# Kernel tuning notes

Measured on AMD Instinct MI355X. Metric: run time of the kernel, lower is better.

## Reference

```python
"""Hybrid chunk-causal streaming-encoder trunk, DEPTH layers over all SEQ positions.

Even layers: parallel head groups of (A) multi-scale causal pooling mixer and (B) short gated
convolution mixer sharing one combined input projection and one output projection.
Odd layers: (C) gated linear attention (GLA, chunked form with a low-rank data-dependent gate).
Every layer: pre-RMSNorm token mixer + residual, pre-RMSNorm gated ConvFFN + residual.
Final RMSNorm.

Inputs: x (BATCH, SEQ, D_MODEL) float32 plus per-layer parameters (stacked by layer type).
Output: (BATCH, SEQ, D_MODEL).
"""
import jax, jax.numpy as jnp
from jax import lax

D_MODEL = 1024
BATCH = 8
SEQ = 4096
DEPTH = 2

CHUNK = 64
N_EVEN = (DEPTH + 1) // 2
N_ODD = DEPTH // 2
EPS = 1e-6

POOL_WINDOWS = (2, 4, 8, 16)
POOL_GROUP = D_MODEL // 8
POOL_WIDTH = POOL_GROUP * len(POOL_WINDOWS)
SC_WIDTH = D_MODEL // 2
CONV_WIDTH = 3
AB_IN = POOL_WIDTH + 3 * SC_WIDTH
AB_OUT = POOL_WIDTH + SC_WIDTH
GLA_HEADS = 4
GLA_DK = D_MODEL // 2
GLA_DV = D_MODEL
GLA_HK = GLA_DK // GLA_HEADS
GLA_HV = GLA_DV // GLA_HEADS
GLA_RANK = 16
GLA_TAU = 16.0
GLA_IN = 2 * GLA_DK + 2 * GLA_DV + GLA_RANK
D_FF = 2816


def rmsnorm(x, g):
    xf = x.astype(jnp.float32)
    y = xf * lax.rsqrt(jnp.mean(xf * xf, axis=-1, keepdims=True) + EPS)
    return (y * g.astype(jnp.float32)).astype(x.dtype)


def causal_dwconv(u, w, b):
    """Depthwise causal conv over positions. u (B,S,C), w (K,C) with w[K-1] on the current frame."""
    k = w.shape[0]
    s = u.shape[1]
    up = jnp.pad(u, ((0, 0), (k - 1, 0), (0, 0)))
    y = b
    for i in range(k):
        y = y + up[:, i:i + s] * w[i]
    return y


def pool_mixer(u, w, b, scale):
    """u (B,S,POOL_WIDTH): group g takes trailing mean over POOL_WINDOWS[g] frames minus the frame,
    then a per-group linear map and a per-channel scale."""
    bsz, s, _ = u.shape
    t = jnp.arange(1, s + 1, dtype=jnp.float32)[None, :, None]
    uf = u.astype(jnp.float32)
    outs = []
    for gi, win in enumerate(POOL_WINDOWS):
        ug = uf[..., gi * POOL_GROUP:(gi + 1) * POOL_GROUP]
        c = jnp.cumsum(ug, axis=1)
        c_lag = jnp.pad(c, ((0, 0), (win, 0), (0, 0)))[:, :s]
        mean = (c - c_lag) / jnp.minimum(t, float(win))
        outs.append(mean - ug)
    p = jnp.stack(outs, axis=2).astype(u.dtype)
    y = jnp.einsum('bsgc,gcd->bsgd', p, w).reshape(bsz, s, POOL_WIDTH) + b
    return y * scale


def gla_mixer(h, w_g2, b_g, norm_g):
    """h (B,S,GLA_IN) from the combined projection. Returns gated, normed GLA output (B,S,GLA_DV)."""
    bsz, s, _ = h.shape
    f32 = jnp.float32
    q, k, v, r, gl = jnp.split(h, [GLA_DK, 2 * GLA_DK, 2 * GLA_DK + GLA_DV, 2 * GLA_DK + 2 * GLA_DV], axis=-1)
    g = jax.nn.log_sigmoid((gl @ w_g2 + b_g).astype(f32)) / GLA_TAU
    n = s // CHUNK

    def heads(t, hd):
        return t.astype(f32).reshape(bsz, n, CHUNK, GLA_HEADS, hd).transpose(0, 3, 1, 2, 4)

    q = heads(q, GLA_HK) * (GLA_HK ** -0.5)
    k = heads(k, GLA_HK)
    v = heads(v, GLA_HV)
    bcum = jnp.cumsum(heads(g, GLA_HK), axis=3)
    b_last = bcum[:, :, :, -1:]
    q_in = q * jnp.exp(bcum)
    k_in = k * jnp.exp(-bcum)
    mask = jnp.tril(jnp.ones((CHUNK, CHUNK), dtype=bool))
    att = jnp.where(mask, jnp.einsum('bhnlk,bhnmk->bhnlm', q_in, k_in), 0.0)
    o_intra = jnp.einsum('bhnlm,bhnmv->bhnlv', att, v)
    kv = jnp.einsum('bhnlk,bhnlv->bhnkv', k * jnp.exp(b_last - bcum), v)
    decay = jnp.exp(b_last[:, :, :, 0])

    def step(state, inp):
        kv_n, d_n = inp
        return d_n[..., None] * state + kv_n, state

    init = jnp.zeros((bsz, GLA_HEADS, GLA_HK, GLA_HV), f32)
    _, states = lax.scan(step, init, (jnp.moveaxis(kv, 2, 0), jnp.moveaxis(decay, 2, 0)))
    states = jnp.moveaxis(states, 0, 2)
    o = o_intra + jnp.einsum('bhnlk,bhnkv->bhnlv', q_in, states)
    o = o.transpose(0, 2, 3, 1, 4).reshape(bsz, s, GLA_HEADS, GLA_HV)
    o = o * lax.rsqrt(jnp.mean(o * o, axis=-1, keepdims=True) + EPS) * norm_g.astype(f32)
    o = o.reshape(bsz, s, GLA_DV) * jax.nn.silu(r.astype(f32))
    return o.astype(h.dtype)


def conv_ffn(h, w_up, conv_w, conv_b, w_down):
    u, v = jnp.split(h @ w_up, 2, axis=-1)
    u = causal_dwconv(u, conv_w, conv_b)
    return (jax.nn.gelu(u, approximate=False) * v) @ w_down


def setup_inputs(seed: int = 0) -> dict:
    key = jax.random.key(seed)
    ks = jax.random.split(key, 24)
    nrm = jax.random.normal
    f = jnp.float32
    return {
        "x": nrm(ks[0], (BATCH, SEQ, D_MODEL), f),
        "mix_norm": 1.0 + 0.02 * nrm(ks[1], (DEPTH, D_MODEL), f),
        "ffn_norm": 1.0 + 0.02 * nrm(ks[2], (DEPTH, D_MODEL), f),
        "ab_w_in": nrm(ks[3], (N_EVEN, D_MODEL, AB_IN), f) * D_MODEL ** -0.5,
        "pool_w": nrm(ks[4], (N_EVEN, len(POOL_WINDOWS), POOL_GROUP, POOL_GROUP), f) * POOL_GROUP ** -0.5,
        "pool_b": 0.02 * nrm(ks[5], (N_EVEN, POOL_WIDTH), f),
        "pool_scale": 1.0 + 0.02 * nrm(ks[6], (N_EVEN, POOL_WIDTH), f),
        "sc_conv_w": nrm(ks[7], (N_EVEN, CONV_WIDTH, SC_WIDTH), f) * CONV_WIDTH ** -0.5,
        "sc_conv_b": 0.02 * nrm(ks[8], (N_EVEN, SC_WIDTH), f),
        "ab_w_out": nrm(ks[9], (N_EVEN, AB_OUT, D_MODEL), f) * AB_OUT ** -0.5,
        "gla_w_in": nrm(ks[10], (N_ODD, D_MODEL, GLA_IN), f) * D_MODEL ** -0.5,
        "gla_w_g2": nrm(ks[11], (N_ODD, GLA_RANK, GLA_DK), f) * GLA_RANK ** -0.5,
        "gla_b_g": 0.1 * nrm(ks[12], (N_ODD, GLA_DK), f),
        "gla_norm": 1.0 + 0.02 * nrm(ks[13], (N_ODD, GLA_HV), f),
        "gla_w_out": nrm(ks[14], (N_ODD, GLA_DV, D_MODEL), f) * GLA_DV ** -0.5,
        "ffn_w_up": nrm(ks[15], (DEPTH, D_MODEL, 2 * D_FF), f) * D_MODEL ** -0.5,
        "ffn_conv_w": nrm(ks[16], (DEPTH, CONV_WIDTH, D_FF), f) * CONV_WIDTH ** -0.5,
        "ffn_conv_b": 0.02 * nrm(ks[17], (DEPTH, D_FF), f),
        "ffn_w_down": nrm(ks[18], (DEPTH, D_FF, D_MODEL), f) * D_FF ** -0.5,
        "final_norm": 1.0 + 0.02 * nrm(ks[19], (D_MODEL,), f),
    }


def reference(x, mix_norm, ffn_norm, ab_w_in, pool_w, pool_b, pool_scale, sc_conv_w, sc_conv_b,
              ab_w_out, gla_w_in, gla_w_g2, gla_b_g, gla_norm, gla_w_out, ffn_w_up, ffn_conv_w,
              ffn_conv_b, ffn_w_down, final_norm):
    for l in range(DEPTH):
        hn = rmsnorm(x, mix_norm[l])
        i = l // 2
        if l % 2 == 0:
            h = hn @ ab_w_in[i]
            pu, sb, sc, sx = jnp.split(h, [POOL_WIDTH, POOL_WIDTH + SC_WIDTH, POOL_WIDTH + 2 * SC_WIDTH], axis=-1)
            ya = pool_mixer(pu, pool_w[i], pool_b[i], pool_scale[i])
            yb = sb * causal_dwconv(sc * sx, sc_conv_w[i], sc_conv_b[i])
            y = jnp.concatenate([ya, yb], axis=-1) @ ab_w_out[i]
        else:
            y = gla_mixer(hn @ gla_w_in[i], gla_w_g2[i], gla_b_g[i], gla_norm[i]) @ gla_w_out[i]
        x = x + y
        x = x + conv_ffn(rmsnorm(x, ffn_norm[l]), ffn_w_up[l], ffn_conv_w[l], ffn_conv_b[l], ffn_w_down[l])
    return rmsnorm(x, final_norm)
```

## Files before the change

### kernel.hip

```cpp
#include <hip/hip_runtime.h>
#include <hip/hip_cooperative_groups.h>
#include <cstdio>
#include <cstdint>
namespace cg = cooperative_groups;
__device__ __forceinline__ int fresh_tid() { int t = threadIdx.x; asm volatile("" : "+v"(t)); return t; }
namespace pg8 {
#define PG8_LAS __attribute__((address_space(3)))
typedef unsigned short bf16_t;
typedef short bf16x8 __attribute__((ext_vector_type(8)));
typedef float f32x4 __attribute__((ext_vector_type(4)));
typedef unsigned u32x4 __attribute__((ext_vector_type(4)));
constexpr int BM = 256, BK = 64, HALF = 128, HTB = HALF * BK * 2  , STAGE_BYTES = 8 * HTB, NXCD = 8, WGM = 8;

__host__ __device__ __forceinline__ int lds_byte(int r, int c) { const int st = (r >> 4) * 2 + (c >> 5), rr = r & 15, cc = c & 31, ob = rr * 64 + cc * 2; return st * 1024 + (ob ^ (((ob >> 9) & 1) << 5)); }
__host__ __device__ __forceinline__ void stage_rc(int b, int& R, int& C) { const int st = b / 1024, sb = b % 1024, swz = sb ^ (((sb >> 9) & 1) << 5); R = (st >> 1) * 16 + swz / 64; C = (st & 1) * 32 + (swz % 64) / 2; }
__host__ __device__ __forceinline__ int perm32(int rho) { const int n = rho >> 4, i = rho & 15; return 8 * (i >> 2) + 4 * n + (i & 3); }

struct Unit { int pm, pn; };
struct Gemm { const bf16_t* A; const bf16_t* Bt; int M, N, K; };

struct StaticOrder {
    int nM, nN, nwg, G, c;
    __host__ __device__ void init(int M, int N, int G_, int c_) { nM = M / BM; nN = N / BM; nwg = nM * nN; G = G_; c = c_; }
    __host__ __device__ bool next(int i, Unit& u) const {
// ... 298 lines not shown
        }
    }
};
}
#define LAS __attribute__((address_space(3)))
typedef unsigned short bf16;
typedef unsigned v4u __attribute__((ext_vector_type(4)));
typedef unsigned v2u __attribute__((ext_vector_type(2)));
typedef float f32x4 __attribute__((ext_vector_type(4)));
typedef float f32x2 __attribute__((ext_vector_type(2)));
typedef short bf16x8 __attribute__((ext_vector_type(8)));
constexpr int NWAVES = 8, NTHR = 512;
constexpr int BATCH = 8, SEQ = 4096, D = 1024, M = BATCH * SEQ, FFD = 2816, NUP = 2 * FFD, NAB = 2048, NGLA = 3584, GLA_SRC_N = 3088;
constexpr float EPS = 1e-6f;
constexpr size_t MiB = 1u << 20;
constexpr size_t WS_DEC = 1 * MiB, WS_ULAST = 2 * MiB, WS_UFIRST = 5 * MiB, WS_VFIRST = 8 * MiB;
constexpr size_t WS_WABIN = 12 * MiB, WS_WABOUT = 16 * MiB, WS_WGLAIN = 18 * MiB, WS_WGLAOUT = 25 * MiB, WS_WUP = 27 * MiB  , WS_WDN = 49 * MiB  ;
constexpr size_t WS_XN = 64 * MiB, WS_CAT = 128 * MiB, WS_H = 192 * MiB, WS_XS = 416 * MiB  , WS_END = 480 * MiB;
constexpr int LDS_BYTES = 147456, XCH_OFF = 131072;
#ifndef PHM
#define PHM 0xffff
#endif

__device__ __forceinline__ float bflo(unsigned w) { return __builtin_bit_cast(float, w << 16); }
__device__ __forceinline__ float bfhi(unsigned w) { return __builtin_bit_cast(float, w & 0xffff0000u); }
__device__ __forceinline__ unsigned pk2(float lo, float hi) { return pg8::cvt_pk_bf16(lo, hi); }
__device__ __forceinline__ float wave_sum(float v) {
#pragma unroll
    for (int o = 1; o < 64; o <<= 1) v += __shfl_xor(v, o);
    return v;
}
#define LDS_WAIT() asm volatile("s_waitcnt lgkmcnt(0)" ::: "memory")

__device__ __forceinline__ void transpose_item(const float* W, int ldw, int K, bf16* WT, int k0, int n0, int trow0, LAS float* scr, int lane, const float* g = nullptr) {
    float tv[32];
#pragma unroll
    for (int i = 0; i < 32; ++i) { const int kk = 2 * i + (lane >> 5); tv[i] = W[(size_t)(k0 + kk) * ldw + n0 + (lane & 31)]; }
#pragma unroll
    for (int i = 0; i < 32; ++i) { const int kk = 2 * i + (lane >> 5); scr[kk * 33 + (lane & 31)] = tv[i] * (g ? g[k0 + kk] : 1.f); }
    LDS_WAIT(); asm volatile("" ::: "memory");
    const int c = lane & 7;
#pragma unroll
    for (int j = 0; j < 4; ++j) { const int n = (lane >> 3) + 8 * j; const LAS float* s = scr + (8 * c) * 33 + n;
        v4u o; o.x = pk2(s[0 * 33], s[1 * 33]); o.y = pk2(s[2 * 33], s[3 * 33]); o.z = pk2(s[4 * 33], s[5 * 33]); o.w = pk2(s[6 * 33], s[7 * 33]);
        *(v4u*)(WT + (size_t)(trow0 + n) * K + k0 + 8 * c) = o; }
    LDS_WAIT(); asm volatile("" ::: "memory");
}

struct Args { const float* in[20]; float* out; unsigned char* ws; };

__device__ __forceinline__ void convert_rows(const float* X, bf16* XS, float* rss, int gw, int ngw, int lane) {
#pragma unroll 2
    for (int m = gw; m < M; m += ngw) {
        const f32x4* xr = (const f32x4*)(X + (size_t)m * D) + lane;
        f32x4 v[4]; float s = 0.f;
#pragma unroll
        for (int j = 0; j < 4; ++j) { v[j] = xr[64 * j]; s += (v[j].x * v[j].x + v[j].y * v[j].y) + (v[j].z * v[j].z + v[j].w * v[j].w); }
        s = wave_sum(s);
        unsigned long long* o8 = (unsigned long long*)(XS + (size_t)m * D) + lane;
#pragma unroll
        for (int j = 0; j < 4; ++j) o8[64 * j] = (unsigned long long)pk2(v[j].x, v[j].y) | ((unsigned long long)pk2(v[j].z, v[j].w) << 32);
        if (lane < 4) rss[(size_t)lane * 32768 + m] = lane == 0 ? s : 0.f;
    }
}
__device__ __forceinline__ void final_norm_rows(const bf16* XS, float* OUT, const float* g, const float* rss, int gw, int ngw, int lane) {
    f32x4 gv[4];
#pragma unroll
    for (int j = 0; j < 4; ++j) gv[j] = ((const f32x4*)g)[lane + 64 * j];
#pragma unroll 4
    for (int m = gw; m < M; m += ngw) {
        const v2u* xr = (const v2u*)(XS + (size_t)m * D) + lane; f32x4* orow = (f32x4*)(OUT + (size_t)m * D) + lane;
        const float rstd = rsqrtf(((rss[m] + rss[32768 + m]) + (rss[65536 + m] + rss[98304 + m])) * (1.f / D) + EPS);
#pragma unroll
        for (int j = 0; j < 4; ++j) { const v2u w = xr[64 * j]; orow[64 * j] = (f32x4){bflo(w.x), bfhi(w.x), bflo(w.y), bfhi(w.y)} * rstd * gv[j]; }
    }
}

__device__ __forceinline__ void unpack8(const v4u w, float (&f)[8]) {
    f[0] = bflo(w.x); f[1] = bfhi(w.x); f[2] = bflo(w.y); f[3] = bfhi(w.y); f[4] = bflo(w.z); f[5] = bfhi(w.z); f[6] = bflo(w.w); f[7] = bfhi(w.w);
}
__device__ __forceinline__ void ab_mixer(const bf16* H, bf16* CAT, const float* pool_b, const float* pool_scale, const float* scw, const float* scb, int wg, int nwg, int tid) {
    const int cv = tid & 127, sub = tid >> 7;
    float pa[8], pb[8], pc[8], pd[8];
    if (cv < 64) {
#pragma unroll
        for (int e = 0; e < 8; ++e) { pa[e] = pool_b[cv * 8 + e]; pb[e] = pool_scale[cv * 8 + e]; pc[e] = 0.f; pd[e] = 0.f; }
    } else {
        const int c = (cv - 64) * 8;
#pragma unroll
        for (int e = 0; e < 8; ++e) { pa[e] = scw[c + e]; pb[e] = scw[512 + c + e]; pc[e] = scw[1024 + c + e]; pd[e] = scb[c + e]; }
    }
    for (int chunk = wg * 4 + sub; chunk < M / 32; chunk += nwg * 4) {
        const int r0 = chunk * 32, t0 = r0 & (SEQ - 1);
        bf16* outp = CAT + (size_t)r0 * D + cv * 8;
        if (cv < 64) {
            const int win = 2 << (cv >> 4);
            const bf16* p = H + (size_t)r0 * NAB + cv * 8;
            float s[8], f[8];
#pragma unroll
            for (int e = 0; e < 8; ++e) s[e] = 0.f;
            if (t0 > 0) for (int i = 1; i < win; ++i) { unpack8(*(const v4u*)(p - (size_t)i * NAB), f);
#pragma unroll
                for (int e = 0; e < 8; ++e) s[e] += f[e]; }
#pragma unroll 4
            for (int jr = 0; jr < 32; ++jr) {
                const int t = t0 + jr; float cur[8], y[8];
                unpack8(*(const v4u*)(p + (size_t)jr * NAB), cur);
                if (jr >= 1 && t >= win) { unpack8(*(const v4u*)(p + (ptrdiff_t)(jr - win) * NAB), f);
#pragma unroll
                    for (int e = 0; e < 8; ++e) s[e] -= f[e]; }
#pragma unroll
                for (int e = 0; e < 8; ++e) s[e] += cur[e];
                const float inv = 1.f / (float)((t + 1) < win ? (t + 1) : win);
#pragma unroll
                for (int e = 0; e < 8; ++e) y[e] = (s[e] * inv - cur[e] + pa[e]) * pb[e];
                v4u o; o.x = pk2(y[0], y[1]); o.y = pk2(y[2], y[3]); o.z = pk2(y[4], y[5]); o.w = pk2(y[6], y[7]);
                *(v4u*)(outp + (size_t)jr * D) = o;
            }
        } else {
            const bf16* p = H + (size_t)r0 * NAB + (cv - 64) * 8;
            float p1[8], p2[8], a[8], b[8];
#pragma unroll
            for (int e = 0; e < 8; ++e) { p1[e] = 0.f; p2[e] = 0.f; }
            if (t0 > 0) { unpack8(*(const v4u*)(p - NAB + 1024), a); unpack8(*(const v4u*)(p - NAB + 1536), b);
#pragma unroll
                for (int e = 0; e < 8; ++e) p1[e] = a[e] * b[e];
                unpack8(*(const v4u*)(p - 2 * NAB + 1024), a); unpack8(*(const v4u*)(p - 2 * NAB + 1536), b);
#pragma unroll
                for (int e = 0; e < 8; ++e) p2[e] = a[e] * b[e]; }
#pragma unroll 4
            for (int jr = 0; jr < 32; ++jr) {
                float sb[8], y[8];
                unpack8(*(const v4u*)(p + (size_t)jr * NAB + 512), sb); unpack8(*(const v4u*)(p + (size_t)jr * NAB + 1024), a); unpack8(*(const v4u*)(p + (size_t)jr * NAB + 1536), b);
#pragma unroll
                for (int e = 0; e < 8; ++e) { const float pr = a[e] * b[e]; y[e] = sb[e] * (pd[e] + pc[e] * pr + pb[e] * p1[e] + pa[e] * p2[e]); p2[e] = p1[e]; p1[e] = pr; }
                v4u o; o.x = pk2(y[0], y[1]); o.y = pk2(y[2], y[3]); o.z = pk2(y[4], y[5]); o.w = pk2(y[6], y[7]);
                *(v4u*)(outp + (size_t)jr * D) = o;
            }
        }
    }
}

__device__ __forceinline__ float gate_log(float z) { return (fminf(z, 0.f) - __logf(1.f + __expf(-fabsf(z)))) * (1.f / 16.f); }
__device__ __forceinline__ void gla_prep(bf16* H, bf16* KDT, float* DEC, const float* b_g, int wg, int nwg, int tid) {
    const int half = tid >> 8, cp = tid & 255, c = 2 * cp;
    const float bg0 = b_g[c], bg1 = b_g[c + 1];
    const float QS = 0.08838834764831845f;
    for (int it = wg * 2 + half; it < BATCH * 64; it += nwg * 2) {
        bf16* base = H + (size_t)it * 64 * NGLA + c;
        unsigned cg[8], cq[8], ck[8], ng[8], nq[8], nk[8];
#pragma unroll
        for (int m = 0; m < 8; ++m) { const bf16* rp = base + (size_t)m * NGLA; cg[m] = *(const unsigned*)(rp + 3072); cq[m] = *(const unsigned*)rp; ck[m] = *(const unsigned*)(rp + 512); }
        float c0 = 0.f, c1 = 0.f;
        v4u* o0 = (v4u*)(KDT + ((size_t)it * 512 + c) * 64); v4u* o1 = o0 + 8;
        for (int g = 0; g < 8; ++g) {
            bf16* gb = base + (size_t)(g * 8) * NGLA;
            if (g < 7) {
#pragma unroll
                for (int m = 0; m < 8; ++m) { const bf16* rp = gb + (size_t)(8 + m) * NGLA; ng[m] = *(const unsigned*)(rp + 3072); nq[m] = *(const unsigned*)rp; nk[m] = *(const unsigned*)(rp + 512); }
            }
            unsigned kd0[4], kd1[4]; float h0 = 0.f, h1 = 0.f;
#pragma unroll
            for (int m = 0; m < 8; ++m) { bf16* rp = gb + (size_t)m * NGLA;
                c0 += gate_log(bflo(cg[m]) + bg0); c1 += gate_log(bfhi(cg[m]) + bg1);
                const float d0 = bflo(ck[m]) * __expf(-c0), d1 = bfhi(ck[m]) * __expf(-c1);
                *(unsigned*)rp = pk2(bflo(cq[m]) * QS * __expf(c0), bfhi(cq[m]) * QS * __expf(c1));
                *(unsigned*)(rp + 512) = pk2(d0, d1);
                if (m & 1) { kd0[m >> 1] = pk2(h0, d0); kd1[m >> 1] = pk2(h1, d1); } else { h0 = d0; h1 = d1; } }
            o0[g] = (v4u){kd0[0], kd0[1], kd0[2], kd0[3]}; o1[g] = (v4u){kd1[0], kd1[1], kd1[2], kd1[3]};
#pragma unroll
            for (int m = 0; m < 8; ++m) { cg[m] = ng[m]; cq[m] = nq[m]; ck[m] = nk[m]; }
        }
        *(f32x2*)(DEC + (size_t)it * 512 + c) = (f32x2){__expf(c0), __expf(c1)};
    }
}

constexpr int QP = 136, MP = 72;
constexpr int L_Q = 0, L_K = L_Q + 64 * QP * 2, L_KD = L_K + 64 * QP * 2, L_VT = L_KD + 128 * MP * 2, L_A = L_VT + 32 * MP * 2, L_ST = L_A + 64 * MP * 2, L_SCAN_END = L_ST + 2 * 32 * QP * 2;
static_assert(L_SCAN_END <= XCH_OFF, "scan LDS");
__device__ __forceinline__ bf16x8 ldfrag(const LAS unsigned char* p) { return *(const LAS bf16x8*)p; }
__device__ __forceinline__ void gla_scan(LAS unsigned char* lds, const bf16* H, const bf16* KDT, const float* DEC, bf16* O, int wg, int nwg, int tid) {
    const int wave = __builtin_amdgcn_readfirstlane(tid >> 6), lane = tid & 63, l16 = lane & 15, lq = lane >> 4;
    for (int item = wg; item < 256; item += nwg) {
        const int x = item & 7, j = item >> 3, bh = x * 4 + (j >> 3), vs = j & 7, b = bh >> 2, h = bh & 3;
        __syncthreads();
        for (int i = tid; i < 2 * 32 * QP / 2; i += NTHR) ((LAS unsigned*)(lds + L_ST))[i] = 0u;
        f32x4 S[2] = {(f32x4){0.f, 0.f, 0.f, 0.f}, (f32x4){0.f, 0.f, 0.f, 0.f}};
        const int r0 = tid >> 4, c16 = tid & 15, hk0 = tid >> 3, c8k = tid & 7, mv = (tid & 255) >> 2, c8v = tid & 3;
        const bf16* pq = H + ((size_t)b * SEQ + r0) * NGLA + h * 128 + c16 * 8;
        const bf16* pkd = KDT + (((size_t)(b * 64)) * 512 + h * 128 + hk0) * 64 + c8k * 8;
        const bf16* pv = H + ((size_t)b * SEQ + mv) * NGLA + 1024 + h * 256 + vs * 32 + c8v * 8;
        const float* pdec = DEC + ((size_t)(b * 64)) * 512 + h * 128 + 16 * wave + 4 * lq;
        v4u rq0 = *(const v4u*)pq, rq1 = *(const v4u*)(pq + (size_t)32 * NGLA), rk0 = *(const v4u*)(pq + 512), rk1 = *(const v4u*)(pq + (size_t)32 * NGLA + 512);
        v4u rd0 = *(const v4u*)pkd, rd1 = *(const v4u*)(pkd + 64 * 64), rv = *(const v4u*)pv;
        f32x4 rdec = *(const f32x4*)pdec;
        for (int n = 0; n < 64; ++n) {
            const size_t row0 = (size_t)b * SEQ + n * 64;
            *(LAS v4u*)(lds + L_Q + (r0 * QP + c16 * 8) * 2) = rq0; *(LAS v4u*)(lds + L_Q + ((r0 + 32) * QP + c16 * 8) * 2) = rq1;
            *(LAS v4u*)(lds + L_K + (r0 * QP + c16 * 8) * 2) = rk0; *(LAS v4u*)(lds + L_K + ((r0 + 32) * QP + c16 * 8) * 2) = rk1;
            *(LAS v4u*)(lds + L_KD + (hk0 * MP + c8k * 8) * 2) = rd0; *(LAS v4u*)(lds + L_KD + ((hk0 + 64) * MP + c8k * 8) * 2) = rd1;
            if (tid < 256) { LAS bf16* vt = (LAS bf16*)(lds + L_VT) + (c8v * 8) * MP + mv;
                vt[0 * MP] = (bf16)(rv.x & 0xffff); vt[1 * MP] = (bf16)(rv.x >> 16); vt[2 * MP] = (bf16)(rv.y & 0xffff); vt[3 * MP] = (bf16)(rv.y >> 16);
                vt[4 * MP] = (bf16)(rv.z & 0xffff); vt[5 * MP] = (bf16)(rv.z >> 16); vt[6 * MP] = (bf16)(rv.w & 0xffff); vt[7 * MP] = (bf16)(rv.w >> 16); }
            const f32x4 dec = rdec;
            __syncthreads();
            if (n + 1 < 64) {
                pq += (size_t)64 * NGLA; pkd += 512 * 64; pv += (size_t)64 * NGLA; pdec += 512;
                rq0 = *(const v4u*)pq; rq1 = *(const v4u*)(pq + (size_t)32 * NGLA); rk0 = *(const v4u*)(pq + 512); rk1 = *(const v4u*)(pq + (size_t)32 * NGLA + 512);
                rd0 = *(const v4u*)pkd; rd1 = *(const v4u*)(pkd + 64 * 64); rv = *(const v4u*)pv; rdec = *(const f32x4*)pdec;
            }
            { const int qi = wave >> 1, jv = wave & 1; f32x4 o = (f32x4){0.f, 0.f, 0.f, 0.f};
#pragma unroll
              for (int t = 0; t < 2; ++t) if (2 * t <= qi) {
                  f32x4 a0 = (f32x4){0.f, 0.f, 0.f, 0.f}, a1 = a0;
#pragma unroll
                  for (int kk = 0; kk < 4; ++kk) a0 = __builtin_amdgcn_mfma_f32_16x16x32_bf16(ldfrag(lds + L_K + ((32 * t + l16) * QP + kk * 32 + lq * 8) * 2), ldfrag(lds + L_Q + ((16 * qi + l16) * QP + kk * 32 + lq * 8) * 2), a0, 0, 0, 0);
                  if (2 * t == qi) {
#pragma unroll
                      for (int ii = 0; ii < 4; ++ii) if (4 * lq + ii > l16) a0[ii] = 0.f; }
                  if (2 * t + 1 <= qi) {
#pragma unroll
                      for (int kk = 0; kk < 4; ++kk) a1 = __builtin_amdgcn_mfma_f32_16x16x32_bf16(ldfrag(lds + L_K + ((32 * t + 16 + l16) * QP + kk * 32 + lq * 8) * 2), ldfrag(lds + L_Q + ((16 * qi + l16) * QP + kk * 32 + lq * 8) * 2), a1, 0, 0, 0);
                      if (2 * t + 1 == qi) {
#pragma unroll
                          for (int ii = 0; ii < 4; ++ii) if (4 * lq + ii > l16) a1[ii] = 0.f; } }
                  const v4u bw = (v4u){pk2(a0[0], a0[1]), pk2(a0[2], a0[3]), pk2(a1[0], a1[1]), pk2(a1[2], a1[3])};
                  const v2u v0 = *(const LAS v2u*)(lds + L_VT + ((16 * jv + l16) * MP + 32 * t + 4 * lq) * 2), v1 = *(const LAS v2u*)(lds + L_VT + ((16 * jv + l16) * MP + 32 * t + 16 + 4 * lq) * 2);
                  const v4u aw = (v4u){v0.x, v0.y, v1.x, v1.y};
                  o = __builtin_amdgcn_mfma_f32_16x16x32_bf16(__builtin_bit_cast(bf16x8, aw), __builtin_bit_cast(bf16x8, bw), o, 0, 0, 0); }
#pragma unroll
              for (int kk = 0; kk < 4; ++kk) o = __builtin_amdgcn_mfma_f32_16x16x32_bf16(ldfrag(lds + L_ST + ((n & 1) * 32 * QP + (16 * jv + l16) * QP + kk * 32 + lq * 8) * 2), ldfrag(lds + L_Q + ((16 * qi + l16) * QP + kk * 32 + lq * 8) * 2), o, 0, 0, 0);
              *(v2u*)(O + (row0 + 16 * qi + l16) * D + h * 256 + vs * 32 + 16 * jv + 4 * lq) = (v2u){pk2(o[0], o[1]), pk2(o[2], o[3])}; }
#pragma unroll
            for (int jv = 0; jv < 2; ++jv) {
#pragma unroll
                for (int kk = 0; kk < 2; ++kk) S[jv] = __builtin_amdgcn_mfma_f32_16x16x32_bf16(ldfrag(lds + L_KD + ((16 * wave + l16) * MP + kk * 32 + lq * 8) * 2), ldfrag(lds + L_VT + ((16 * jv + l16) * MP + kk * 32 + lq * 8) * 2), S[jv], 0, 0, 0);
                S[jv] = S[jv] * dec;
                *(LAS v2u*)(lds + L_ST + (((n + 1) & 1) * 32 * QP + (16 * jv + l16) * QP + 16 * wave + 4 * lq) * 2) = (v2u){pk2(S[jv][0], S[jv][1]), pk2(S[jv][2], S[jv][3])}; }
            __syncthreads();
        }
    }
}
__device__ __forceinline__ void gla_post(const bf16* O, const bf16* H, bf16* CAT, const float* gnorm, int gw, int ngw, int lane) {
    const int hs = lane >> 5, cl = (lane & 31) * 8;
    float gn[8];
#pragma unroll
    for (int e = 0; e < 8; ++e) gn[e] = gnorm[cl + e];
#pragma unroll 2
    for (int m = gw; m < M; m += ngw) {
        v4u ow[2], rw[2];
#pragma unroll
        for (int p = 0; p < 2; ++p) { ow[p] = *(const v4u*)(O + (size_t)m * D + (hs + 2 * p) * 256 + cl); rw[p] = *(const v4u*)(H + (size_t)m * NGLA + 2048 + (hs + 2 * p) * 256 + cl); }
#pragma unroll
        for (int p = 0; p < 2; ++p) { float o[8], r[8], y[8]; unpack8(ow[p], o); unpack8(rw[p], r);
            float ss = 0.f;
#pragma unroll
            for (int e = 0; e < 8; ++e) ss += o[e] * o[e];
#pragma unroll
            for (int sh = 1; sh < 32; sh <<= 1) ss += __shfl_xor(ss, sh);
            const float rs = rsqrtf(ss * (1.f / 256.f) + EPS);
#pragma unroll
            for (int e = 0; e < 8; ++e) y[e] = o[e] * rs * gn[e] * (r[e] / (1.f + __expf(-r[e])));
            *(v4u*)(CAT + (size_t)m * D + (hs + 2 * p) * 256 + cl) = (v4u){pk2(y[0], y[1]), pk2(y[2], y[3]), pk2(y[4], y[5]), pk2(y[6], y[7])}; }
    }
}

#define XB_TMO      128
#define XB_XCNT(j)  (256  + 64 * (j))
#define XB_XSUB(j)  (1280 + 64 * (j))
#define XB_XGEN(j)  (2304 + 64 * (j))
#define XB_TOP      3328
#define XB_TOPGEN   3392
#define XCD_BAR_WORDS 3456
#define XB_SPIN_CAP (1u << 18)

__device__ __forceinline__ unsigned xb_ld(unsigned* p)              { return __hip_atomic_load(p, __ATOMIC_RELAXED, __HIP_MEMORY_SCOPE_AGENT); }
__device__ __forceinline__ unsigned xb_add(unsigned* p, unsigned v) { return __hip_atomic_fetch_add(p, v, __ATOMIC_RELAXED, __HIP_MEMORY_SCOPE_AGENT); }
__device__ __forceinline__ unsigned xb_xcc_id() { return (unsigned)__builtin_amdgcn_s_getreg((3 << 11) | 20) & 0xFu; }
#define XB_SPIN(cond, bar) do { unsigned _sp = 0; while (cond) { __builtin_amdgcn_s_sleep(1); \
    if ((++_sp & 255u) == 0u) { if (xb_ld(&(bar)[XB_TMO])) break; if (_sp > XB_SPIN_CAP) { atomicAdd(&(bar)[XB_TMO], 1u); break; } } } } while (0)

struct XcdBarrier {
    unsigned* bar; unsigned x;
    volatile LAS unsigned* st;
};

__device__ __forceinline__ XcdBarrier xcd_barrier_post(unsigned* bar, volatile LAS unsigned* st) {
    XcdBarrier b; b.bar = bar; b.x = xb_xcc_id(); b.st = st;
    if (threadIdx.x == 0) (void)xb_add(&bar[XB_XCNT(b.x)], 1u);
    return b;
}
__device__ __forceinline__ void xcd_barrier_complete(unsigned* bar, unsigned x, unsigned& nloc, unsigned& nx) {
    const unsigned G = gridDim.x * gridDim.y * gridDim.z;
    unsigned sum, cnt, mine, sp = 0u;
    for (;;) {
        sum = 0u; cnt = 0u; mine = 0u;
#pragma unroll
        for (unsigned j = 0; j < 16; ++j) { const unsigned c = xb_ld(&bar[XB_XCNT(j)]); sum += c; cnt += (c > 0u) ? 1u : 0u; mine = (j == x) ? c : mine; }
        if (sum == G) break;
        __builtin_amdgcn_s_sleep(1);
        if ((++sp & 255u) == 0u) { if (xb_ld(&bar[XB_TMO])) break; if (sp > XB_SPIN_CAP) { atomicAdd(&bar[XB_TMO], 1u); break; } }
    }
    nloc = mine > 0u ? mine : 1u; nx = cnt > 0u ? cnt : 1u;
}

__device__ __forceinline__ void xcd_barrier(const XcdBarrier& b) {
    asm volatile("s_waitcnt vmcnt(0)" ::: "memory");
    __syncthreads();
    if (threadIdx.x == 0) {
        unsigned* bar = b.bar;
        __builtin_amdgcn_s_waitcnt(0);
        unsigned nloc = b.st[0], nx = b.st[1];
        if (nloc == 0u) { xcd_barrier_complete(bar, b.x, nloc, nx); b.st[0] = nloc; b.st[1] = nx; }
        const unsigned old = xb_add(&bar[XB_XSUB(b.x)], 1u);
        const unsigned gen = old / nloc;
        if (old + 1u == (gen + 1u) * nloc) {
            __builtin_amdgcn_fence(__ATOMIC_RELEASE, "agent");
            asm volatile("s_waitcnt vmcnt(0)" ::: "memory");
            const unsigned og = xb_add(&bar[XB_TOP], 1u);
            const unsigned tg = og / nx;
            if (og + 1u == (tg + 1u) * nx) xb_add(&bar[XB_TOPGEN], 1u);
            else XB_SPIN(xb_ld(&bar[XB_TOPGEN]) == tg, bar);
            __builtin_amdgcn_fence(__ATOMIC_ACQUIRE, "agent");
            xb_add(&bar[XB_XGEN(b.x)], 1u);
            asm volatile("s_waitcnt vmcnt(0)" ::: "memory");
        } else {
            XB_SPIN(xb_ld(&bar[XB_XGEN(b.x)]) == gen, bar);
            __builtin_amdgcn_fence(__ATOMIC_ACQUIRE, "agent");
            asm volatile("s_waitcnt vmcnt(0)" ::: "memory");
        }
    }
    __syncthreads();
}

#define GRID_SYNC() do { XcdBarrier b_; b_.bar = (unsigned*)(GAS unsigned*)karg(21); b_.x = xb_xcc_id(); b_.st = (volatile LAS unsigned*)(lds + MISC_OFF); xcd_barrier(b_); } while (0)
constexpr int MISC_OFF = XCH_OFF + 8192;
#define GAS __attribute__((address_space(1)))
typedef const __attribute__((address_space(4))) unsigned long long* kaptr_t;
__device__ __forceinline__ unsigned long long karg(int k) { kaptr_t p = (kaptr_t)__builtin_amdgcn_kernarg_segment_ptr(); asm volatile("" : "+s"(p)); return p[k]; }
#define INF(k) ((const float*)(const GAS float*)karg(k))
#define XOUT() ((float*)(GAS float*)karg(20))
#define WSB(off) ((bf16*)(GAS bf16*)(karg(21) + (off)))
#define WSF(off) ((float*)(GAS float*)(karg(21) + (off)))
#define RSSP(i) WSF(60 * MiB + (size_t)(i) * 524288)
__global__ void __launch_bounds__(NTHR, 2) fwd_megakernel(Args args) {
    extern __shared__ __attribute__((aligned(16))) unsigned char lds_raw[];
    cg::grid_group grid = cg::this_grid();
    LAS unsigned char* lds = (LAS unsigned char*)lds_raw;
    { const int tid = threadIdx.x; if (tid < 2) ((LAS unsigned*)(lds + MISC_OFF))[tid] = 0u; }
    __syncthreads();
    grid.sync();
    (void)xcd_barrier_post((unsigned*)(GAS unsigned*)karg(21), (volatile LAS unsigned*)(lds + MISC_OFF));
    (void)args;
#define WAVE_IDS() const int tid_ = fresh_tid(), lane = tid_ & 63, wave = __builtin_amdgcn_readfirstlane(tid_ >> 6), G = gridDim.x, wg = blockIdx.x, gw = wg * NWAVES + wave, ngw = G * NWAVES

    {
        WAVE_IDS();
        LAS float* scr = (LAS float*)(lds + wave * 16384);
        constexpr int I_ABIN = 16 * 48, I_ABOUT = 16 * 32, I_GLAIN = 16 * 96, I_GLAOUT = 16 * 32, I_UP = 16 * 176, I_DN = 44 * 32;
        constexpr int NITEMS = I_ABIN + I_ABOUT + I_GLAIN + I_GLAOUT + 2 * I_UP + 2 * I_DN;
        for (int it = gw; it < NITEMS; it += ngw) {
            int r = it;
            if (r < I_ABIN) { const int kb = r / 48, nb = r % 48; transpose_item(INF(3), NAB, D, WSB(WS_WABIN), kb * 64, 512 + nb * 32, 512 + nb * 32, scr, lane, INF(1)); continue; } r -= I_ABIN;
            if (r < I_ABOUT) { const int kb = r / 32, nb = r % 32; transpose_item(INF(9), D, D, WSB(WS_WABOUT), kb * 64, nb * 32, nb * 32, scr, lane); continue; } r -= I_ABOUT;
            if (r < I_GLAIN) { const int kb = r / 96, nb = r % 96; transpose_item(INF(10), GLA_SRC_N, D, WSB(WS_WGLAIN), kb * 64, nb * 32, nb * 32, scr, lane, INF(1) + D); continue; } r -= I_GLAIN;
            if (r < I_GLAOUT) { const int kb = r / 32, nb = r % 32; transpose_item(INF(14), D, D, WSB(WS_WGLAOUT), kb * 64, nb * 32, nb * 32, scr, lane); continue; } r -= I_GLAOUT;
            if (r < 2 * I_UP) { const int l = r / I_UP, q = r % I_UP, kb = q / 176, nb = q % 176, n0 = nb * 32, isv = n0 >= FFD, ch = isv ? n0 - FFD : n0;
                transpose_item(INF(15) + (size_t)l * D * NUP, NUP, D, WSB(WS_WUP) + (size_t)l * NUP * D, kb * 64, n0, (ch >> 7) * 256 + isv * 128 + (ch & 127), scr, lane, INF(2) + (size_t)l * D); continue; } r -= 2 * I_UP;
            { const int l = r / I_DN, q = r % I_DN, kb = q / 32, nb = q % 32;
                transpose_item(INF(18) + (size_t)l * FFD * D, D, FFD, WSB(WS_WDN) + (size_t)l * D * FFD, kb * 64, nb * 32, nb * 32, scr, lane); }
        }
        { const float* abin = INF(3); const float* poolw = INF(4); const float* glain = INF(10); const float* wg2 = INF(11); const float* mn1 = INF(1) + D; const float* mn0 = INF(1); bf16* W_ABIN = WSB(WS_WABIN); bf16* W_GLAIN = WSB(WS_WGLAIN);
        for (int idx = wg * NTHR + tid_; idx < 256 * 512; idx += G * NTHR) {
            const int k4 = idx >> 9, n = idx & 511, g = n >> 7, nn = n & 127;
            const float* wi = abin + (size_t)(4 * k4) * NAB + g * 128; const float* pw = poolw + (size_t)g * 128 * 128 + nn;
            float s0 = 0.f, s1 = 0.f, s2 = 0.f, s3 = 0.f;
#pragma unroll 8
            for (int c = 0; c < 128; ++c) { const float w = pw[c * 128]; s0 += wi[c] * w; s1 += wi[NAB + c] * w; s2 += wi[2 * NAB + c] * w; s3 += wi[3 * NAB + c] * w; }
            { const f32x4 m0 = *(const f32x4*)(mn0 + 4 * k4); *(v2u*)(W_ABIN + (size_t)n * D + 4 * k4) = (v2u){pk2(s0 * m0[0], s1 * m0[1]), pk2(s2 * m0[2], s3 * m0[3])}; }
            const float* gi = glain + (size_t)(4 * k4) * GLA_SRC_N + 3072; const float* g2 = wg2 + n;
            float t0 = 0.f, t1 = 0.f, t2 = 0.f, t3 = 0.f;
#pragma unroll
            for (int r = 0; r < 16; ++r) { const float w = g2[r * 512]; t0 += gi[r] * w; t1 += gi[GLA_SRC_N + r] * w; t2 += gi[2 * GLA_SRC_N + r] * w; t3 += gi[3 * GLA_SRC_N + r] * w; }
            const f32x4 mg = *(const f32x4*)(mn1 + 4 * k4);
            *(v2u*)(W_GLAIN + (size_t)(3072 + n) * D + 4 * k4) = (v2u){pk2(t0 * mg[0], t1 * mg[1]), pk2(t2 * mg[2], t3 * mg[3])};
        } }
        convert_rows(INF(0), WSB(WS_XS), RSSP(4), gw, ngw, lane);
    }
    GRID_SYNC();

    for (int l = 0; l < 2; ++l) {
        { const int N = (l == 0) ? NAB : NGLA;
          pg8::Gemm g{WSB(WS_XS), (l == 0) ? WSB(WS_WABIN) : WSB(WS_WGLAIN), M, N, D}; pg8::StaticOrder S; S.init(M, N, gridDim.x, blockIdx.x);
          pg8::EpiBf16P E{WSB(WS_H), N, (l == 0) ? (const float*)RSSP(4) : (const float*)RSSP(1), (LAS float*)(lds + XCH_OFF)};
          if (PHM & 1) pg8::gemm_phase<pg8::EpiBf16P, pg8::StaticOrder, true, true>(lds, g, S, E); }
        GRID_SYNC();
        if (l == 0) {
            if (PHM & 2) ab_mixer(WSB(WS_H), WSB(WS_CAT), INF(5), INF(6), INF(7), INF(8), blockIdx.x, gridDim.x, fresh_tid());
        } else {
            if (PHM & 4) gla_prep(WSB(WS_H), WSB(WS_CAT), WSF(WS_DEC), INF(12), blockIdx.x, gridDim.x, fresh_tid());
            GRID_SYNC();
            if (PHM & 8) gla_scan(lds, WSB(WS_H), WSB(WS_CAT), WSF(WS_DEC), WSB(WS_XN), blockIdx.x, gridDim.x, fresh_tid());
            GRID_SYNC();
            { WAVE_IDS(); if (PHM & 16) gla_post(WSB(WS_XN), WSB(WS_H), WSB(WS_CAT), INF(13), gw, ngw, lane); }
        }
        GRID_SYNC();
        { pg8::Gemm g{WSB(WS_CAT), (l == 0) ? WSB(WS_WABOUT) : WSB(WS_WGLAOUT), M, D, D}; pg8::StaticOrder S; S.init(M, D, gridDim.x, blockIdx.x);
          pg8::EpiRes E{(const float*)nullptr, WSB(WS_XS), D, RSSP(2 * l), (LAS float*)(lds + XCH_OFF)};
          if (PHM & 32) pg8::gemm_phase<pg8::EpiRes, pg8::StaticOrder, true, true>(lds, g, S, E); }
        GRID_SYNC();
        { pg8::Gemm g{WSB(WS_XS), WSB(WS_WUP) + (size_t)l * NUP * D, M, NUP, D}; pg8::StaticOrder S; S.init(M, NUP, gridDim.x, blockIdx.x);
          pg8::EpiFfnUp E{WSB(WS_H), INF(16) + (size_t)l * 3 * FFD, INF(17) + (size_t)l * FFD, WSF(WS_ULAST), WSF(WS_UFIRST), WSF(WS_VFIRST), (LAS f32x4*)(lds + XCH_OFF), RSSP(2 * l)};
          if (PHM & 64) pg8::gemm_phase<pg8::EpiFfnUp, pg8::StaticOrder, true, true, true>(lds, g, S, E); }
        GRID_SYNC();
        { pg8::Gemm g{WSB(WS_H), WSB(WS_WDN) + (size_t)l * D * FFD, M, D, FFD}; pg8::StaticOrder S; S.init(M, D, gridDim.x, blockIdx.x);
          if (PHM & 256) {
          const float* cw = INF(16) + (size_t)l * 3 * FFD; const float* cb = INF(17) + (size_t)l * FFD;
          const float* ULAST = WSF(WS_ULAST); const float* UFIRST = WSF(WS_UFIRST); const float* VFIRST = WSF(WS_VFIRST); bf16* ACT = WSB(WS_H);
          pg8::Unit u;
          for (int i = 0; S.next(i, u); ++i) {
              if ((u.pm & 15) == 0) continue;
              for (int c4 = fresh_tid(); c4 < FFD / 4; c4 += NTHR) {
                  const int ch = 4 * c4;
                  const f32x4 uf0 = *(const f32x4*)(UFIRST + (size_t)(u.pm * 2) * FFD + ch), uf1 = *(const f32x4*)(UFIRST + (size_t)(u.pm * 2 + 1) * FFD + ch);
                  const f32x4 ul0 = *(const f32x4*)(ULAST + (size_t)((u.pm - 1) * 2) * FFD + ch), ul1 = *(const f32x4*)(ULAST + (size_t)((u.pm - 1) * 2 + 1) * FFD + ch);
                  const f32x4 vf0 = *(const f32x4*)(VFIRST + (size_t)(u.pm * 2) * FFD + ch), vf1 = *(const f32x4*)(VFIRST + (size_t)(u.pm * 2 + 1) * FFD + ch);
                  const f32x4 a0 = *(const f32x4*)(cw + ch), a1 = *(const f32x4*)(cw + FFD + ch), a2 = *(const f32x4*)(cw + 2 * FFD + ch), bb = *(const f32x4*)(cb + ch);
                  const f32x4 u0 = bb + a0 * ul0 + a1 * ul1 + a2 * uf0, u1 = bb + a0 * ul1 + a1 * uf0 + a2 * uf1;
                  const f32x2 g00 = pg8::gelu_pk((f32x2){u0[0], u0[1]}), g01 = pg8::gelu_pk((f32x2){u0[2], u0[3]}), g10 = pg8::gelu_pk((f32x2){u1[0], u1[1]}), g11 = pg8::gelu_pk((f32x2){u1[2], u1[3]});
                  *(v2u*)(ACT + (size_t)(u.pm * 256) * FFD + ch) = (v2u){pk2(g00.x * vf0[0], g00.y * vf0[1]), pk2(g01.x * vf0[2], g01.y * vf0[3])};
                  *(v2u*)(ACT + (size_t)(u.pm * 256 + 1) * FFD + ch) = (v2u){pk2(g10.x * vf1[0], g10.y * vf1[1]), pk2(g11.x * vf1[2], g11.y * vf1[3])};
              }
          }
          asm volatile("s_waitcnt vmcnt(0)" ::: "memory"); __syncthreads();
          }
          if (l == 0 || gridDim.x != 256) { pg8::EpiRes E{(const float*)nullptr, WSB(WS_XS), D, RSSP(2 * l + 1), (LAS float*)(lds + XCH_OFF)};
              pg8::gemm_phase<pg8::EpiRes, pg8::StaticOrder, true, true>(lds, g, S, E); }
          else { pg8::EpiResFinal E{WSB(WS_XS), XOUT(), D, RSSP(3), INF(19), (unsigned*)(GAS unsigned*)(karg(21) + 16384), (LAS float*)(lds + XCH_OFF)};
              pg8::gemm_phase<pg8::EpiResFinal, pg8::StaticOrder, true, true>(lds, g, S, E); } }
        if (l == 0) GRID_SYNC();
    }
    if (gridDim.x != 256) { GRID_SYNC(); WAVE_IDS(); final_norm_rows(WSB(WS_XS), XOUT(), INF(19), RSSP(3), gw, ngw, lane); }
}

extern "C" void kernel_launch(void* const* d_in, const int* in_sizes, int n_in, void* d_out, int out_size, void* d_ws, size_t ws_size, hipStream_t stream) {
    static int grid_blocks = 0;
    if (grid_blocks == 0) {
        if (n_in != 20 || out_size != M * D || ws_size < WS_END) { fprintf(stderr, "kernel_launch: unexpected shapes (n_in %d out %d ws %zu)\n", n_in, out_size, ws_size); grid_blocks = -1; return; }
        int dev = 0, cus = 0, per_cu = 0;
        hipGetDevice(&dev); hipDeviceGetAttribute(&cus, hipDeviceAttributeMultiprocessorCount, dev);
        if (hipFuncSetAttribute((const void*)fwd_megakernel, hipFuncAttributeMaxDynamicSharedMemorySize, LDS_BYTES) != hipSuccess) fprintf(stderr, "kernel_launch: hipFuncSetAttribute failed\n");
        if (hipOccupancyMaxActiveBlocksPerMultiprocessor(&per_cu, (const void*)fwd_megakernel, NTHR, LDS_BYTES) != hipSuccess || per_cu < 1) { fprintf(stderr, "kernel_launch: occupancy query says %d\n", per_cu); per_cu = 1; }
        (void)hipGetLastError();
        grid_blocks = cus * per_cu;
    }
    if (grid_blocks < 0) return;
    if (hipMemsetAsync(d_ws, 0, 65536, stream) != hipSuccess) { fprintf(stderr, "kernel_launch: memset failed\n"); return; }
    Args a{};
    for (int i = 0; i < 20; ++i) a.in[i] = (const float*)d_in[i];
    a.out = (float*)d_out; a.ws = (unsigned char*)d_ws;
    void* kargs[] = {&a};
    hipError_t e = hipLaunchCooperativeKernel((const void*)fwd_megakernel, dim3(grid_blocks), dim3(NTHR), kargs, LDS_BYTES, stream);
    if (e != hipSuccess) fprintf(stderr, "cooperative launch failed: %s (grid %d)\n", hipGetErrorString(e), grid_blocks);
}
```

Before: 1.900 ms.

## Use LDS transpose reads in GLA scan instead of a pre-transposed decayed-K buffer

gla_prep no longer writes a separate transposed copy of the decayed keys (KDT). The scan instead reads the decayed K already staged in LDS, and V in row-major form, using ds_read_tr16_b64 transpose loads to build the MFMA operands. This drops one global write/read stream of K and the scalar per-element V transpose stores into LDS. It also shrinks the scan's LDS footprint. The cost is more transpose-read instructions in the inner loop and reliance on the gfx950 transpose-load builtin being correct for this layout.

```diff
diff --git a/kernel.hip b/kernel.hip
--- a/kernel.hip
+++ b/kernel.hip
@@ -474,22 +474,19 @@
 #pragma unroll
         for (int m = 0; m < 8; ++m) { const bf16* rp = base + (size_t)m * NGLA; cg[m] = *(const unsigned*)(rp + 3072); cq[m] = *(const unsigned*)rp; ck[m] = *(const unsigned*)(rp + 512); }
         float c0 = 0.f, c1 = 0.f;
-        v4u* o0 = (v4u*)(KDT + ((size_t)it * 512 + c) * 64); v4u* o1 = o0 + 8;
         for (int g = 0; g < 8; ++g) {
             bf16* gb = base + (size_t)(g * 8) * NGLA;
             if (g < 7) {
 #pragma unroll
                 for (int m = 0; m < 8; ++m) { const bf16* rp = gb + (size_t)(8 + m) * NGLA; ng[m] = *(const unsigned*)(rp + 3072); nq[m] = *(const unsigned*)rp; nk[m] = *(const unsigned*)(rp + 512); }
             }
-            unsigned kd0[4], kd1[4]; float h0 = 0.f, h1 = 0.f;
 #pragma unroll
             for (int m = 0; m < 8; ++m) { bf16* rp = gb + (size_t)m * NGLA;
                 c0 += gate_log(bflo(cg[m]) + bg0); c1 += gate_log(bfhi(cg[m]) + bg1);
                 const float d0 = bflo(ck[m]) * __expf(-c0), d1 = bfhi(ck[m]) * __expf(-c1);
                 *(unsigned*)rp = pk2(bflo(cq[m]) * QS * __expf(c0), bfhi(cq[m]) * QS * __expf(c1));
                 *(unsigned*)(rp + 512) = pk2(d0, d1);
-                if (m & 1) { kd0[m >> 1] = pk2(h0, d0); kd1[m >> 1] = pk2(h1, d1); } else { h0 = d0; h1 = d1; } }
-            o0[g] = (v4u){kd0[0], kd0[1], kd0[2], kd0[3]}; o1[g] = (v4u){kd1[0], kd1[1], kd1[2], kd1[3]};
+            }
 #pragma unroll
             for (int m = 0; m < 8; ++m) { cg[m] = ng[m]; cq[m] = nq[m]; ck[m] = nk[m]; }
         }
@@ -497,39 +494,39 @@
     }
 }
 
-constexpr int QP = 136, MP = 72;
-constexpr int L_Q = 0, L_K = L_Q + 64 * QP * 2, L_KD = L_K + 64 * QP * 2, L_VT = L_KD + 128 * MP * 2, L_A = L_VT + 32 * MP * 2, L_ST = L_A + 64 * MP * 2, L_SCAN_END = L_ST + 2 * 32 * QP * 2;
+constexpr int QP = 136, VP = 40;
+constexpr int L_Q = 0, L_K = L_Q + 64 * QP * 2, L_V = L_K + 64 * QP * 2, L_ST = L_V + 64 * VP * 2, L_SCAN_END = L_ST + 2 * 32 * QP * 2;
 static_assert(L_SCAN_END <= XCH_OFF, "scan LDS");
+typedef short v4i16_t __attribute__((ext_vector_type(4)));
 __device__ __forceinline__ bf16x8 ldfrag(const LAS unsigned char* p) { return *(const LAS bf16x8*)p; }
-__device__ __forceinline__ void gla_scan(LAS unsigned char* lds, const bf16* H, const bf16* KDT, const float* DEC, bf16* O, int wg, int nwg, int tid) {
+__device__ __forceinline__ v4i16_t ldtr(const LAS unsigned char* img, int pitch, int row0, int col0, int l16) {
+    return __builtin_amdgcn_ds_read_tr16_b64_v4i16((LAS v4i16_t*)(img + (row0 + (l16 >> 2)) * pitch + (col0 + 4 * (l16 & 3)) * 2)); }
+__device__ __forceinline__ bf16x8 cat8(v4i16_t a, v4i16_t b) { return __builtin_shufflevector(a, b, 0, 1, 2, 3, 4, 5, 6, 7); }
+__device__ __forceinline__ void gla_scan(LAS unsigned char* lds, const bf16* H, const float* DEC, bf16* O, int wg, int nwg, int tid) {
     const int wave = __builtin_amdgcn_readfirstlane(tid >> 6), lane = tid & 63, l16 = lane & 15, lq = lane >> 4;
     for (int item = wg; item < 256; item += nwg) {
         const int x = item & 7, j = item >> 3, bh = x * 4 + (j >> 3), vs = j & 7, b = bh >> 2, h = bh & 3;
         __syncthreads();
         for (int i = tid; i < 2 * 32 * QP / 2; i += NTHR) ((LAS unsigned*)(lds + L_ST))[i] = 0u;
         f32x4 S[2] = {(f32x4){0.f, 0.f, 0.f, 0.f}, (f32x4){0.f, 0.f, 0.f, 0.f}};
-        const int r0 = tid >> 4, c16 = tid & 15, hk0 = tid >> 3, c8k = tid & 7, mv = (tid & 255) >> 2, c8v = tid & 3;
+        const int r0 = tid >> 4, c16 = tid & 15, mv = (tid & 255) >> 2, c8v = tid & 3;
         const bf16* pq = H + ((size_t)b * SEQ + r0) * NGLA + h * 128 + c16 * 8;
-        const bf16* pkd = KDT + (((size_t)(b * 64)) * 512 + h * 128 + hk0) * 64 + c8k * 8;
         const bf16* pv = H + ((size_t)b * SEQ + mv) * NGLA + 1024 + h * 256 + vs * 32 + c8v * 8;
         const float* pdec = DEC + ((size_t)(b * 64)) * 512 + h * 128 + 16 * wave + 4 * lq;
         v4u rq0 = *(const v4u*)pq, rq1 = *(const v4u*)(pq + (size_t)32 * NGLA), rk0 = *(const v4u*)(pq + 512), rk1 = *(const v4u*)(pq + (size_t)32 * NGLA + 512);
-        v4u rd0 = *(const v4u*)pkd, rd1 = *(const v4u*)(pkd + 64 * 64), rv = *(const v4u*)pv;
+        v4u rv = *(const v4u*)pv;
         f32x4 rdec = *(const f32x4*)pdec;
         for (int n = 0; n < 64; ++n) {
             const size_t row0 = (size_t)b * SEQ + n * 64;
             *(LAS v4u*)(lds + L_Q + (r0 * QP + c16 * 8) * 2) = rq0; *(LAS v4u*)(lds + L_Q + ((r0 + 32) * QP + c16 * 8) * 2) = rq1;
             *(LAS v4u*)(lds + L_K + (r0 * QP + c16 * 8) * 2) = rk0; *(LAS v4u*)(lds + L_K + ((r0 + 32) * QP + c16 * 8) * 2) = rk1;
-            *(LAS v4u*)(lds + L_KD + (hk0 * MP + c8k * 8) * 2) = rd0; *(LAS v4u*)(lds + L_KD + ((hk0 + 64) * MP + c8k * 8) * 2) = rd1;
-            if (tid < 256) { LAS bf16* vt = (LAS bf16*)(lds + L_VT) + (c8v * 8) * MP + mv;
-                vt[0 * MP] = (bf16)(rv.x & 0xffff); vt[1 * MP] = (bf16)(rv.x >> 16); vt[2 * MP] = (bf16)(rv.y & 0xffff); vt[3 * MP] = (bf16)(rv.y >> 16);
-                vt[4 * MP] = (bf16)(rv.z & 0xffff); vt[5 * MP] = (bf16)(rv.z >> 16); vt[6 * MP] = (bf16)(rv.w & 0xffff); vt[7 * MP] = (bf16)(rv.w >> 16); }
+            if (tid < 256) *(LAS v4u*)(lds + L_V + (mv * VP + c8v * 8) * 2) = rv;
             const f32x4 dec = rdec;
             __syncthreads();
             if (n + 1 < 64) {
-                pq += (size_t)64 * NGLA; pkd += 512 * 64; pv += (size_t)64 * NGLA; pdec += 512;
+                pq += (size_t)64 * NGLA; pv += (size_t)64 * NGLA; pdec += 512;
                 rq0 = *(const v4u*)pq; rq1 = *(const v4u*)(pq + (size_t)32 * NGLA); rk0 = *(const v4u*)(pq + 512); rk1 = *(const v4u*)(pq + (size_t)32 * NGLA + 512);
-                rd0 = *(const v4u*)pkd; rd1 = *(const v4u*)(pkd + 64 * 64); rv = *(const v4u*)pv; rdec = *(const f32x4*)pdec;
+                rv = *(const v4u*)pv; rdec = *(const f32x4*)pdec;
             }
             { const int qi = wave >> 1, jv = wave & 1; f32x4 o = (f32x4){0.f, 0.f, 0.f, 0.f};
 #pragma unroll
@@ -547,17 +544,19 @@
 #pragma unroll
                           for (int ii = 0; ii < 4; ++ii) if (4 * lq + ii > l16) a1[ii] = 0.f; } }
                   const v4u bw = (v4u){pk2(a0[0], a0[1]), pk2(a0[2], a0[3]), pk2(a1[0], a1[1]), pk2(a1[2], a1[3])};
-                  const v2u v0 = *(const LAS v2u*)(lds + L_VT + ((16 * jv + l16) * MP + 32 * t + 4 * lq) * 2), v1 = *(const LAS v2u*)(lds + L_VT + ((16 * jv + l16) * MP + 32 * t + 16 + 4 * lq) * 2);
-                  const v4u aw = (v4u){v0.x, v0.y, v1.x, v1.y};
-                  o = __builtin_amdgcn_mfma_f32_16x16x32_bf16(__builtin_bit_cast(bf16x8, aw), __builtin_bit_cast(bf16x8, bw), o, 0, 0, 0); }
+                  const bf16x8 aw = cat8(ldtr(lds + L_V, VP * 2, 32 * t + 4 * lq, 16 * jv, l16), ldtr(lds + L_V, VP * 2, 32 * t + 16 + 4 * lq, 16 * jv, l16));
+                  o = __builtin_amdgcn_mfma_f32_16x16x32_bf16(aw, __builtin_bit_cast(bf16x8, bw), o, 0, 0, 0); }
 #pragma unroll
               for (int kk = 0; kk < 4; ++kk) o = __builtin_amdgcn_mfma_f32_16x16x32_bf16(ldfrag(lds + L_ST + ((n & 1) * 32 * QP + (16 * jv + l16) * QP + kk * 32 + lq * 8) * 2), ldfrag(lds + L_Q + ((16 * qi + l16) * QP + kk * 32 + lq * 8) * 2), o, 0, 0, 0);
               *(v2u*)(O + (row0 + 16 * qi + l16) * D + h * 256 + vs * 32 + 16 * jv + 4 * lq) = (v2u){pk2(o[0], o[1]), pk2(o[2], o[3])}; }
 #pragma unroll
-            for (int jv = 0; jv < 2; ++jv) {
-#pragma unroll
-                for (int kk = 0; kk < 2; ++kk) S[jv] = __builtin_amdgcn_mfma_f32_16x16x32_bf16(ldfrag(lds + L_KD + ((16 * wave + l16) * MP + kk * 32 + lq * 8) * 2), ldfrag(lds + L_VT + ((16 * jv + l16) * MP + kk * 32 + lq * 8) * 2), S[jv], 0, 0, 0);
-                S[jv] = S[jv] * dec;
+            for (int kk = 0; kk < 2; ++kk) {
+                const bf16x8 ka = cat8(ldtr(lds + L_K, QP * 2, 32 * kk + 8 * lq, 16 * wave, l16), ldtr(lds + L_K, QP * 2, 32 * kk + 8 * lq + 4, 16 * wave, l16));
+#pragma unroll
+                for (int jv = 0; jv < 2; ++jv) { const bf16x8 vb = cat8(ldtr(lds + L_V, VP * 2, 32 * kk + 8 * lq, 16 * jv, l16), ldtr(lds + L_V, VP * 2, 32 * kk + 8 * lq + 4, 16 * jv, l16));
+                    S[jv] = __builtin_amdgcn_mfma_f32_16x16x32_bf16(ka, vb, S[jv], 0, 0, 0); } }
+#pragma unroll
+            for (int jv = 0; jv < 2; ++jv) { S[jv] = S[jv] * dec;
                 *(LAS v2u*)(lds + L_ST + (((n + 1) & 1) * 32 * QP + (16 * jv + l16) * QP + 16 * wave + 4 * lq) * 2) = (v2u){pk2(S[jv][0], S[jv][1]), pk2(S[jv][2], S[jv][3])}; }
             __syncthreads();
         }
@@ -722,7 +721,7 @@
         } else {
             if (PHM & 4) gla_prep(WSB(WS_H), WSB(WS_CAT), WSF(WS_DEC), INF(12), blockIdx.x, gridDim.x, fresh_tid());
             GRID_SYNC();
-            if (PHM & 8) gla_scan(lds, WSB(WS_H), WSB(WS_CAT), WSF(WS_DEC), WSB(WS_XN), blockIdx.x, gridDim.x, fresh_tid());
+            if (PHM & 8) gla_scan(lds, WSB(WS_H), WSF(WS_DEC), WSB(WS_XN), blockIdx.x, gridDim.x, fresh_tid());
             GRID_SYNC();
             { WAVE_IDS(); if (PHM & 16) gla_post(WSB(WS_XN), WSB(WS_H), WSB(WS_CAT), INF(13), gw, ngw, lane); }
         }
```

After: 1.845 ms. 2.9% less time.
